# Performance work log

Hardware: AMD Instinct MI355X
Metric: run time of the kernel (lower is better)

The kernel has to match this reference:

```python
import jax, jax.numpy as jnp
from jax import lax

D_MODEL = 1024
BATCH = 16
SEQ = 2048
DEPTH = 1
DEC_BATCH = 8
DEC_SEQ = 64
PAST_LEN = 2048

CHUNK = 64
QUERY_BLOCK = 128
MIX_WIDTH = D_MODEL
RET_HEADS = 4
RET_HEAD_DIM = MIX_WIDTH // 2 // RET_HEADS
RET_WIDTH = RET_HEADS * RET_HEAD_DIM
RET_ROPE_THETA = 10000.0
ATT_HEADS = 8
ATT_HEAD_DIM = (MIX_WIDTH - RET_WIDTH) // ATT_HEADS
ATT_WIDTH = ATT_HEADS * ATT_HEAD_DIM
ATT_KV_HEADS = 2
ATT_ROT_DIM = ATT_HEAD_DIM // 4
ATT_ROPE_THETA = 500000.0
IDX_HEADS = 8
IDX_DIM = 64
IDX_ROT_DIM = IDX_DIM // 4
MAX_TOPK = 256
NORM_EPS = 1e-6
SPLIT_SIZES = (RET_WIDTH, RET_WIDTH, RET_WIDTH, RET_WIDTH,
               ATT_WIDTH, ATT_KV_HEADS * ATT_HEAD_DIM, ATT_KV_HEADS * ATT_HEAD_DIM, ATT_WIDTH,
               IDX_HEADS * IDX_DIM, IDX_DIM, IDX_HEADS)
D_IN = sum(SPLIT_SIZES)
SPLIT_POINTS = tuple(sum(SPLIT_SIZES[:i + 1]) for i in range(len(SPLIT_SIZES) - 1))


def rmsnorm(x, g):
    xf = x.astype(jnp.float32)
    r = lax.rsqrt(jnp.mean(xf * xf, axis=-1, keepdims=True) + NORM_EPS)
    return (xf * r).astype(x.dtype) * g


def rope(x, pos, rot_dim, theta):
    half = rot_dim // 2
    inv = jnp.power(theta, -jnp.arange(half, dtype=jnp.float32) / half)
    ang = pos.astype(jnp.float32)[:, None] * inv[None, :]
    cos = jnp.cos(ang)[None, :, None, :].astype(x.dtype)
    sin = jnp.sin(ang)[None, :, None, :].astype(x.dtype)
    x1 = x[..., :half]
    x2 = x[..., half:rot_dim]
    return jnp.concatenate([x1 * cos - x2 * sin, x2 * cos + x1 * sin, x[..., rot_dim:]], axis=-1)


def retention(q, k, v, s0):
    b, t, h, dk = q.shape
    dv = v.shape[-1]
    c = min(t, CHUNK)
    nc = t // c
    log_gamma = jnp.log1p(-jnp.exp2(-5.0 - jnp.arange(h, dtype=jnp.float32)))
    n = jnp.arange(c, dtype=jnp.float32)
    intra = jnp.exp(log_gamma[:, None, None] * jnp.abs(n[:, None] - n[None, :])).astype(q.dtype)
    to_end = jnp.exp(log_gamma[None, :] * (c - 1.0 - n)[:, None]).astype(q.dtype)
    from_start = jnp.exp(log_gamma[None, :] * (n + 1.0)[:, None]).astype(q.dtype)
    chunk_decay = jnp.exp(log_gamma * c)
    qc = q.reshape(b, nc, c, h, dk)
    kc = k.reshape(b, nc, c, h, dk)
    vc = v.reshape(b, nc, c, h, dv)
    scores = jnp.einsum('bcnhd,bcmhd->bchnm', qc, kc) * intra
    out = jnp.einsum('bchnm,bcmhe->bcnhe', scores, vc)
    kv = jnp.einsum('bcmhd,bcmhe->cbhde', kc * to_end[:, :, None], vc).astype(jnp.float32)

    def step(s, kv_c):
        return s * chunk_decay[None, :, None, None] + kv_c, s

    s_final, s_prev = lax.scan(step, s0.astype(jnp.float32), kv)
    out = out + jnp.einsum('bcnhd,cbhde->bcnhe', qc * from_start[:, :, None], s_prev.astype(q.dtype))
    return out.reshape(b, t, h, dv), s_final.astype(q.dtype)


def dsa_attend(q, qi, wi, qpos, k, v, ki, kpos, topk):
    b, nq, _, hd = q.shape
    logits = jax.nn.relu(jnp.einsum('bqhd,bld->bqhl', qi, ki))
    index = jnp.einsum('bqhl,bqh->bql', logits, wi).astype(jnp.float32)
    admissible = (kpos // CHUNK)[None, :] <= (qpos // CHUNK)[:, None]
    index = jnp.where(admissible[None], index, -jnp.inf)
    top_val, sel = lax.top_k(index, topk)
    valid = jnp.isfinite(top_val)
    gather = jax.vmap(lambda rows, idx: rows[idx])
    kg = gather(k, sel)
    vg = gather(v, sel)
    qg = q.reshape(b, nq, ATT_KV_HEADS, ATT_HEADS // ATT_KV_HEADS, hd)
    s = jnp.einsum('bqkgd,bqnkd->bqkgn', qg, kg).astype(jnp.float32) * (hd ** -0.5)
    s = jnp.where(valid[:, :, None, None, :], s, -jnp.inf)
    p = jax.nn.softmax(s, axis=-1).astype(v.dtype)
    o = jnp.einsum('bqkgn,bqnkd->bqkgd', p, vg)
    return o.reshape(b, nq, ATT_WIDTH)


def mixer_layer(x, pos, ret_state, past_k, past_v, past_ki, norm_g, w_in, ret_gn_g, w_out):
    b, t, _ = x.shape
    h = rmsnorm(x, norm_g)
    proj = jnp.einsum('btd,de->bte', h, w_in)
    rq, rk, rv, rg, aq, ak, av, ag, iq, ik, iw = jnp.split(proj, SPLIT_POINTS, axis=-1)

    rq = rope(rq.reshape(b, t, RET_HEADS, RET_HEAD_DIM), pos, RET_HEAD_DIM, RET_ROPE_THETA)
    rk = rope(rk.reshape(b, t, RET_HEADS, RET_HEAD_DIM), pos, RET_HEAD_DIM, RET_ROPE_THETA) * (RET_HEAD_DIM ** -0.5)
    rv = rv.reshape(b, t, RET_HEADS, RET_HEAD_DIM)
    ro, new_ret = retention(rq, rk, rv, ret_state)
    ro = rmsnorm(ro, ret_gn_g.reshape(RET_HEADS, RET_HEAD_DIM)).reshape(b, t, RET_WIDTH) * jax.nn.silu(rg)

    aq = rope(aq.reshape(b, t, ATT_HEADS, ATT_HEAD_DIM), pos, ATT_ROT_DIM, ATT_ROPE_THETA)
    ak = rope(ak.reshape(b, t, ATT_KV_HEADS, ATT_HEAD_DIM), pos, ATT_ROT_DIM, ATT_ROPE_THETA)
    av = av.reshape(b, t, ATT_KV_HEADS, ATT_HEAD_DIM)
    iq = rope(iq.reshape(b, t, IDX_HEADS, IDX_DIM), pos, IDX_ROT_DIM, ATT_ROPE_THETA)
    ik = rope(ik.reshape(b, t, 1, IDX_DIM), pos, IDX_ROT_DIM, ATT_ROPE_THETA)[:, :, 0]
    iw = iw * (IDX_HEADS ** -0.5 * IDX_DIM ** -0.5)

    if past_k is None:
        n_keys = t
        topk = min(MAX_TOPK, n_keys // 4)
        nb = t // QUERY_BLOCK

        def blocks(a):
            return a.reshape((b, nb, QUERY_BLOCK) + a.shape[2:]).swapaxes(0, 1)

        def attend_block(args):
            qb, qib, wib, posb = args
            return dsa_attend(qb, qib, wib, posb, ak, av, ik, pos, topk)

        ao = lax.map(attend_block, (blocks(aq), blocks(iq), blocks(iw), pos.reshape(nb, QUERY_BLOCK)))
        ao = ao.swapaxes(0, 1).reshape(b, t, ATT_WIDTH)
    else:
        n_keys = past_k.shape[1] + t
        topk = min(MAX_TOPK, n_keys // 4)
        k_all = jnp.concatenate([past_k, ak], axis=1)
        v_all = jnp.concatenate([past_v, av], axis=1)
        ki_all = jnp.concatenate([past_ki, ik], axis=1)
        kpos = jnp.arange(n_keys, dtype=jnp.int32)
        ao = dsa_attend(aq, iq, iw, pos, k_all, v_all, ki_all, kpos, topk)
    ao = ao * jax.nn.silu(ag)

    mix = jnp.einsum('bte,ed->btd', jnp.concatenate([ro, ao], axis=-1), w_out)
    return x + mix, new_ret, ak, av, ik


def setup_inputs(seed: int = 0) -> dict:
    key = jax.random.key(seed)
    ks = jax.random.split(key, 11)
    f32 = jnp.float32
    return {
        'x_prompt': jax.random.normal(ks[0], (BATCH, SEQ, D_MODEL), f32),
        'x_sample': jax.random.normal(ks[1], (DEC_BATCH, DEC_SEQ, D_MODEL), f32),
        'state_ret': 0.05 * jax.random.normal(ks[2], (DEPTH, DEC_BATCH, RET_HEADS, RET_HEAD_DIM, RET_HEAD_DIM), f32),
        'cache_k': jax.random.normal(ks[3], (DEPTH, DEC_BATCH, PAST_LEN, ATT_KV_HEADS, ATT_HEAD_DIM), f32),
        'cache_v': jax.random.normal(ks[4], (DEPTH, DEC_BATCH, PAST_LEN, ATT_KV_HEADS, ATT_HEAD_DIM), f32),
        'cache_kidx': jax.random.normal(ks[5], (DEPTH, DEC_BATCH, PAST_LEN, IDX_DIM), f32),
        'norm_g': 1.0 + 0.05 * jax.random.normal(ks[6], (DEPTH, D_MODEL), f32),
        'w_in': jax.random.normal(ks[7], (DEPTH, D_MODEL, D_IN), f32) * (D_MODEL ** -0.5),
        'ret_gn_g': 1.0 + 0.05 * jax.random.normal(ks[8], (DEPTH, RET_WIDTH), f32),
        'w_out': jax.random.normal(ks[9], (DEPTH, MIX_WIDTH, D_MODEL), f32) * (MIX_WIDTH ** -0.5),
        'final_g': 1.0 + 0.05 * jax.random.normal(ks[10], (D_MODEL,), f32),
    }


def reference(x_prompt, x_sample, state_ret, cache_k, cache_v, cache_kidx, norm_g, w_in, ret_gn_g, w_out, final_g):
    pos_p = jnp.arange(x_prompt.shape[1], dtype=jnp.int32)
    pos_s = PAST_LEN + jnp.arange(x_sample.shape[1], dtype=jnp.int32)
    xp = x_prompt
    xs = x_sample
    ret_p, k_p, v_p, ki_p = [], [], [], []
    ret_s, k_s, v_s, ki_s = [], [], [], []
    for l in range(DEPTH):
        zero_state = jnp.zeros((xp.shape[0], RET_HEADS, RET_HEAD_DIM, RET_HEAD_DIM), xp.dtype)
        xp, sp, kp, vp, ip = mixer_layer(xp, pos_p, zero_state, None, None, None,
                                         norm_g[l], w_in[l], ret_gn_g[l], w_out[l])
        xs, ss, kss, vss, iss = mixer_layer(xs, pos_s, state_ret[l], cache_k[l], cache_v[l], cache_kidx[l],
                                            norm_g[l], w_in[l], ret_gn_g[l], w_out[l])
        ret_p.append(sp); k_p.append(kp); v_p.append(vp); ki_p.append(ip)
        ret_s.append(ss); k_s.append(kss); v_s.append(vss); ki_s.append(iss)
    y_prompt = rmsnorm(xp, final_g)
    y_sample = rmsnorm(xs, final_g)
    return (y_prompt, y_sample,
            jnp.stack(ret_p), jnp.stack(k_p), jnp.stack(v_p), jnp.stack(ki_p),
            jnp.stack(ret_s), jnp.stack(k_s), jnp.stack(v_s), jnp.stack(ki_s))
```

## Files before the change

kernel.hip:

```cpp
#include <hip/hip_runtime.h>
#include <hip/hip_cooperative_groups.h>
#include <stdint.h>
#include <cstdio>
namespace cg = cooperative_groups;

typedef __attribute__((ext_vector_type(8))) short bf16x8;
typedef __attribute__((ext_vector_type(4))) short s16x4;
typedef __attribute__((ext_vector_type(16))) float f32x16;
typedef __attribute__((ext_vector_type(4))) float f32x4;
typedef unsigned short u16;
typedef unsigned long long u64;


#define DI __device__ __forceinline__
#define MFMA32(a, b, c) __builtin_amdgcn_mfma_f32_32x32x16_bf16((a), (b), (c), 0, 0, 0)
#define MFMA16(a, b, c) __builtin_amdgcn_mfma_f32_16x16x32_bf16((a), (b), (c), 0, 0, 0)

#define NTOK 33280
#define NPROMPT 32768
#define LDS_BYTES 163840
#define HALF_LDS 81920
#define LAS __attribute__((address_space(3)))
#define KPITCH 2116

struct Params {
  const float *x_p, *x_s, *state_ret, *cache_k, *cache_v, *cache_kidx, *norm_g, *w_in, *ret_gn_g, *w_out, *final_g;
  float* out;
  unsigned char* ws;
  DI u16* xb() const { return (u16*)(ws + 0ull); }
  DI float* kvT() const { return (float*)(ws + 0ull); }
  DI u16* WtIn() const { return (u16*)(ws + 136314880ull); }
  DI u16* WtOut() const { return (u16*)(ws + 144703488ull); }
  DI u16* qr() const { return (u16*)(ws + 146800640ull); }
  DI u16* kr() const { return (u16*)(ws + 180879360ull); }
  DI u16* sprevT() const { return (u16*)(ws + 214958080ull); }
  DI u16* qi() const { return (u16*)(ws + 214958080ull); }
  DI u16* krT() const { return (u16*)(ws + 249036800ull); }
  DI u16* vrT() const { return (u16*)(ws + 283115520ull); }
  DI u16* gate() const { return (u16*)(ws + 317194240ull); }
  DI u16* mix() const { return (u16*)(ws + 385351680ull); }
  DI u16* qa() const { return (u16*)(ws + 453509120ull); }
  DI u16* kaP() const { return (u16*)(ws + 487587840ull); }
  DI u16* kaS() const { return (u16*)(ws + 495976448ull); }
  DI u16* vaTP() const { return (u16*)(ws + 500301824ull); }
  DI u16* vaTS() const { return (u16*)(ws + 508690432ull); }
  DI u16* kiP() const { return (u16*)(ws + 513015808ull); }
  DI u16* kiS() const { return (u16*)(ws + 517210112ull); }
  DI float* rinv() const { return (float*)(ws + 519372800ull); }
  DI float* wi() const { return (float*)(ws + 519505920ull); }
  DI float* cosR() const { return (float*)(ws + 520570880ull); }
  DI float* sinR() const { return (float*)(ws + 521111552ull); }
  DI float* cosA() const { return (float*)(ws + 521652224ull); }
  DI float* sinA() const { return (float*)(ws + 521719808ull); }
  DI unsigned* bar() const { return (unsigned*)(ws + 530573312ull); }
  DI u64* maskbits() const { return (u64*)(ws + 521787392ull); }
};

#define OUT_Y 0
#define OUT_STP (34078720)
#define OUT_KP (OUT_STP + 1048576)
#define OUT_VP (OUT_KP + 4194304)
#define OUT_KIP (OUT_VP + 4194304)
#define OUT_STS (OUT_KIP + 2097152)
#define OUT_KS (OUT_STS + 524288)
#define OUT_VS (OUT_KS + 65536)
#define OUT_KIS (OUT_VS + 65536)

typedef __bf16 bf16x2_t __attribute__((ext_vector_type(2)));
typedef float f32x2_t __attribute__((ext_vector_type(2)));
typedef unsigned u32x4_t __attribute__((ext_vector_type(4)));
typedef unsigned u32x2_t __attribute__((ext_vector_type(2)));
DI unsigned pk2(float a, float b) { f32x2_t v = {a, b}; bf16x2_t r = __builtin_convertvector(v, bf16x2_t); return __builtin_bit_cast(unsigned, r); }
DI u16 f2bf(float x) { return (u16)(pk2(x, x) & 0xffffu); }
DI bf16x8 ldg8(const u16* p) { return *(const bf16x8*)p; }
DI s16x4 ldg4(const u16* p) { return *(const s16x4*)p; }
DI float siluf(float x) { return x * __builtin_amdgcn_rcpf(1.f + __builtin_amdgcn_exp2f(-1.4426950408889634f * x)); }
DI int lane_id() { return (int)__builtin_amdgcn_mbcnt_hi(~0u, __builtin_amdgcn_mbcnt_lo(~0u, 0u)); }
DI int crow(int reg, int hh) { return (reg & 3) + 8 * (reg >> 2) + 4 * hh; }
DI const float* xrow(const Params& p, int g) { return g < NPROMPT ? p.x_p + (size_t)g * 1024 : p.x_s + (size_t)(g - NPROMPT) * 1024; }
DI float log2gamma(int h) { return log1pf(-exp2f(-5.f - (float)h)) * 1.4426950408889634f; }
DI bf16x8 pack8(float a0, float a1, float a2, float a3, float a4, float a5, float a6, float a7) {
  u32x4_t v = {pk2(a0, a1), pk2(a2, a3), pk2(a4, a5), pk2(a6, a7)};
  return __builtin_bit_cast(bf16x8, v);
}
DI s16x4 pack4(f32x4 v) { u32x2_t o = {pk2(v[0], v[1]), pk2(v[2], v[3])}; return __builtin_bit_cast(s16x4, o); }
DI int wave_sum(int v) {
  v += __builtin_amdgcn_update_dpp(0, v, 0xB1, 0xf, 0xf, false);
  v += __builtin_amdgcn_update_dpp(0, v, 0x4E, 0xf, 0xf, false);
  v += __builtin_amdgcn_update_dpp(0, v, 0x124, 0xf, 0xf, false);
  v += __builtin_amdgcn_update_dpp(0, v, 0x128, 0xf, 0xf, false);
  return __builtin_amdgcn_readlane(v, 0) + __builtin_amdgcn_readlane(v, 16) + __builtin_amdgcn_readlane(v, 32) + __builtin_amdgcn_readlane(v, 48);
}
DI f32x16 zero16() { f32x16 z; for (int i = 0; i < 16; ++i) z[i] = 0.f; return z; }

#define XB_TMO      128
#define XB_XCNT(j)  (256  + 64 * (j))
#define XB_XSUB(j)  (1280 + 64 * (j))
#define XB_XGEN(j)  (2304 + 64 * (j))
#define XB_TOP      3328
#define XB_TOPGEN   3392
#define XB_WG(i)    (3456 + 64 * (i))
#define XCD_BAR_WORDS (3456 + 64 * 256)
#define XB_SPIN_CAP (1u << 18)
DI unsigned xb_ld(unsigned* p) { return __hip_atomic_load(p, __ATOMIC_RELAXED, __HIP_MEMORY_SCOPE_AGENT); }
DI unsigned xb_add(unsigned* p, unsigned v) { return __hip_atomic_fetch_add(p, v, __ATOMIC_RELAXED, __HIP_MEMORY_SCOPE_AGENT); }
DI unsigned xb_xcc_id() { return (unsigned)__builtin_amdgcn_s_getreg((3 << 11) | 20) & 0xFu; }
#define XB_SPIN(cond, bar) do { unsigned _sp = 0; while (cond) { __builtin_amdgcn_s_sleep(1); \
    if ((++_sp & 255u) == 0u) { if (xb_ld(&(bar)[XB_TMO])) break; if (_sp > XB_SPIN_CAP) { atomicAdd(&(bar)[XB_TMO], 1u); break; } } } } while (0)
DI void xcd_barrier_complete(unsigned* bar, unsigned x, unsigned& nloc, unsigned& nx) {
  const unsigned G = gridDim.x * gridDim.y * gridDim.z;
  unsigned sum, cnt, mine, sp = 0u;
  for (;;) {
    sum = 0u; cnt = 0u; mine = 0u;
#pragma unroll
    for (unsigned j = 0; j < 16; ++j) { const unsigned c = xb_ld(&bar[XB_XCNT(j)]); sum += c; cnt += (c > 0u) ? 1u : 0u; mine = (j == x) ? c : mine; }
    if (sum == G) break;
    __builtin_amdgcn_s_sleep(1);
    if ((++sp & 255u) == 0u) { if (xb_ld(&bar[XB_TMO])) break; if (sp > XB_SPIN_CAP) { atomicAdd(&bar[XB_TMO], 1u); break; } }
  }
  nloc = mine > 0u ? mine : 1u; nx = cnt > 0u ? cnt : 1u;
}
DI void xcd_barrier(unsigned* bar, int wave_id) {
  asm volatile("s_waitcnt vmcnt(0)" ::: "memory");
  __syncthreads();
  if (wave_id == 0 && lane_id() == 0) {
    __builtin_amdgcn_s_waitcnt(0);
    const unsigned x = xb_xcc_id();
    unsigned* slot = &bar[XB_WG(blockIdx.x)];
    unsigned nloc = xb_ld(slot), nx = xb_ld(slot + 1);
    if (nloc == 0u) { xcd_barrier_complete(bar, x, nloc, nx); __hip_atomic_store(slot, nloc, __ATOMIC_RELAXED, __HIP_MEMORY_SCOPE_AGENT); __hip_atomic_store(slot + 1, nx, __ATOMIC_RELAXED, __HIP_MEMORY_SCOPE_AGENT); }
    const unsigned old = xb_add(&bar[XB_XSUB(x)], 1u);
    const unsigned gen = old / nloc;
    if (old + 1u == (gen + 1u) * nloc) {
      __builtin_amdgcn_fence(__ATOMIC_RELEASE, "agent");
      asm volatile("s_waitcnt vmcnt(0)" ::: "memory");
      const unsigned og = xb_add(&bar[XB_TOP], 1u);
      const unsigned tg = og / nx;
      if (og + 1u == (tg + 1u) * nx) xb_add(&bar[XB_TOPGEN], 1u);
      else XB_SPIN(xb_ld(&bar[XB_TOPGEN]) == tg, bar);
      __builtin_amdgcn_fence(__ATOMIC_ACQUIRE, "agent");
      xb_add(&bar[XB_XGEN(x)], 1u);
      asm volatile("s_waitcnt vmcnt(0)" ::: "memory");
    } else {
      XB_SPIN(xb_ld(&bar[XB_XGEN(x)]) == gen, bar);
      __builtin_amdgcn_fence(__ATOMIC_ACQUIRE, "agent");
      asm volatile("s_waitcnt vmcnt(0)" ::: "memory");
    }
  }
  __syncthreads();
}

DI void phase_prep(const Params& p, int tid) {
  const int gt = blockIdx.x * 512 + tid, GT = gridDim.x * 512;
  const int lane = tid & 63;
  for (int row0 = (gt >> 6) * 2; row0 < NTOK; row0 += (GT >> 6) * 2) {
    f32x4 v[2][4];
#pragma unroll
    for (int rr = 0; rr < 2; ++rr) {
      const float* sp = xrow(p, row0 + rr);
#pragma unroll
      for (int i = 0; i < 4; ++i) v[rr][i] = *(const f32x4*)(sp + i * 256 + lane * 4);
    }
#pragma unroll
    for (int rr = 0; rr < 2; ++rr) {
      float ss = 0.f;
#pragma unroll
      for (int i = 0; i < 4; ++i) ss += v[rr][i][0] * v[rr][i][0] + v[rr][i][1] * v[rr][i][1] + v[rr][i][2] * v[rr][i][2] + v[rr][i][3] * v[rr][i][3];
#pragma unroll
      for (int o = 32; o >= 1; o >>= 1) ss += __shfl_xor(ss, o);
#pragma unroll
      for (int i = 0; i < 4; ++i) *(s16x4*)(p.xb() + (size_t)(row0 + rr) * 1024 + i * 256 + lane * 4) = pack4(v[rr][i]);
      if (lane == 0) p.rinv()[row0 + rr] = rsqrtf(ss * (1.f / 1024.f) + 1e-6f);
    }
  }
  for (int i = gt; i < 4096 * 128; i += GT) {
    int n = i & 4095, kg = i >> 12;
    int sc = n;
    if (n < 1024) { const int P = n & 127; sc = (n & ~127) + 64 * ((P >> 4) & 1) + 16 * (P >> 5) + (P & 15); }
    float a[8];
#pragma unroll
    for (int j = 0; j < 8; ++j) a[j] = (n < 3912) ? p.w_in[(size_t)(kg * 8 + j) * 3912 + sc] * p.norm_g[kg * 8 + j] : 0.f;
    *(bf16x8*)(p.WtIn() + (size_t)n * 1024 + kg * 8) = pack8(a[0], a[1], a[2], a[3], a[4], a[5], a[6], a[7]);
  }
  for (int i = gt; i < 1024 * 128; i += GT) {
    int n = i % 1024, kg = i / 1024;
    float a[8];
#pragma unroll
    for (int j = 0; j < 8; ++j) a[j] = p.w_out[(size_t)(kg * 8 + j) * 1024 + n];
    *(bf16x8*)(p.WtOut() + (size_t)n * 1024 + kg * 8) = pack8(a[0], a[1], a[2], a[3], a[4], a[5], a[6], a[7]);
  }
  for (int i = gt; i < 2112 * 64; i += GT) {
    int pos = i >> 6, k = i & 63;
    float inv = powf(10000.f, -(float)k / 64.f);
    float ang = (float)pos * inv;
    p.cosR()[i] = cosf(ang); p.sinR()[i] = sinf(ang);
  }
  for (int i = gt; i < 2112 * 8; i += GT) {
    int pos = i >> 3, k = i & 7;
    float inv = powf(500000.f, -(float)k / 8.f);
    float ang = (float)pos * inv;
    p.cosA()[i] = cosf(ang); p.sinA()[i] = sinf(ang);
  }
  for (int i = gt; i < 8 * 2048 * 2 * 8; i += GT) {
    int dg = i & 7, kvh = (i >> 3) & 1, t = (i >> 4) & 2047, b = i >> 15;
    const float* s = p.cache_k + ((size_t)(b * 2048 + t) * 2 + kvh) * 64 + dg * 8;
    *(bf16x8*)(p.kaS() + ((size_t)(b * 2 + kvh) * 2112 + t) * 64 + dg * 8) = pack8(s[0], s[1], s[2], s[3], s[4], s[5], s[6], s[7]);
  }
  for (int i = gt; i < 8 * 2 * 256 * 64; i += GT) {
    int d = i & 63, tg = (i >> 6) & 255, kvh = (i >> 14) & 1, b = i >> 15;
    float a[8];
#pragma unroll
    for (int j = 0; j < 8; ++j) a[j] = p.cache_v[((size_t)(b * 2048 + tg * 8 + j) * 2 + kvh) * 64 + d];
    *(bf16x8*)(p.vaTS() + ((size_t)(b * 2 + kvh) * 64 + d) * 2112 + tg * 8) = pack8(a[0], a[1], a[2], a[3], a[4], a[5], a[6], a[7]);
  }
  for (int i = gt; i < 8 * 2048 * 8; i += GT) {
    int dg = i & 7, t = (i >> 3) & 2047, b = i >> 14;
    const float* s = p.cache_kidx + (size_t)(b * 2048 + t) * 64 + dg * 8;
    *(bf16x8*)(p.kiS() + ((size_t)b * 2112 + t) * 64 + dg * 8) = pack8(s[0], s[1], s[2], s[3], s[4], s[5], s[6], s[7]);
  }
}

namespace pg8 {
constexpr int BM = 256, BK = 64, HALF = 128, HTB = HALF * BK * 2, STAGE_BYTES = 8 * HTB, NXCD = 8, WGM = 8;
DI int lds_byte(int r, int c) { const int st = (r >> 4) * 2 + (c >> 5), rr = r & 15, cc = c & 31, ob = rr * 64 + cc * 2; return st * 1024 + (ob ^ (((ob >> 9) & 1) << 5)); }
DI void stage_rc(int b, int& R, int& C) { const int st = b / 1024, sb = b % 1024, swz = sb ^ (((sb >> 9) & 1) << 5); R = (st >> 1) * 16 + swz / 64; C = (st & 1) * 32 + (swz % 64) / 2; }
struct Unit { int pm, pn; };
struct Gemm { const u16* A; const u16* Bt; int M, N, K; };
struct StaticOrder {
  int nM, nN, nwg, G, c; unsigned long long permtab;
  DI void init(int M, int N, int G_, int c_) { nM = M / BM; nN = N / BM; nwg = nM * nN; G = G_; c = c_; permtab = 0xFEDCBA9876543210ull; }
  DI bool next(int i, Unit& u) const {
    const long L = (long)i * G + c; if (L >= nwg) return false;
    int wgid = (int)L; { const int q = nwg / NXCD, r = nwg % NXCD, xcd = wgid % NXCD, off = wgid / NXCD; wgid = (xcd < r ? xcd * (q + 1) : r * (q + 1) + (xcd - r) * q) + off; }
    const int nig = WGM * nN, gid = wgid / nig, fm = gid * WGM, gsz = (nM - fm) < WGM ? (nM - fm) : WGM;
    u.pm = fm + ((wgid % nig) % gsz); u.pn = (int)((permtab >> (4 * ((wgid % nig) / gsz))) & 15ull); return true;
  }
};
template <class Epi>
DI void gemm_phase(LAS unsigned char* lds, const Gemm g, const StaticOrder& S, const Epi& E, int wave_id) {
  const int wid = wave_id; int lane = lane_id(); asm volatile("" : "+v"(lane)); const int tid = wid * 64 + lane;
  const int wr = wid >> 2, wc = wid & 3, fr = lane & 15, fq = lane >> 4;
  const int K = g.K, nt = K / BK;
  unsigned voffA[2], voffB[2];
#pragma unroll
  for (int i = 0; i < 2; ++i) { int R, C; stage_rc(tid * 16 + i * 8192, R, C); voffA[i] = (unsigned)(R * K + C) * 2u; voffB[i] = voffA[i]; }
  const size_t kstep = (size_t)(BK * 2);
  const size_t hstep = (size_t)HALF * K * 2;
  const size_t tstep = 2 * hstep;
  const unsigned ldsw = (unsigned)wid * 1024u;
  const int aoff = lds_byte(wr * 64 + fr, fq * 8), boff = lds_byte(wc * 32 + fr, fq * 8);
#define PG8_SA(b, h) (((b) * 2 + (h)) * HTB)
#define PG8_SB(b, h) ((4 + (b) * 2 + (h)) * HTB)
#define PG8_STAGE(bufoff, gbase, voff) do { _Pragma("unroll") for (int _i = 0; _i < 2; ++_i) \
    __builtin_amdgcn_global_load_lds((const unsigned*)((const char*)(gbase) + (voff)[_i]), (LAS unsigned*)(lds + (bufoff) + ldsw + _i * 8192), 16, 0, 0); } while (0)
#define PG8_LDA(dst, b, h) do { _Pragma("unroll") for (int m = 0; m < 4; ++m) _Pragma("unroll") for (int k = 0; k < 2; ++k) dst[m][k] = *(const LAS bf16x8*)(lds + PG8_SA(b, h) + aoff + m * 2048 + k * 1024); } while (0)
#define PG8_LDB(dst, b, h) do { _Pragma("unroll") for (int n = 0; n < 2; ++n) _Pragma("unroll") for (int k = 0; k < 2; ++k) dst[n][k] = *(const LAS bf16x8*)(lds + PG8_SB(b, h) + boff + n * 2048 + k * 1024); } while (0)
#define PG8_MMA(ai, bj, At, Bt) do { __builtin_amdgcn_s_setprio(1); _Pragma("unroll") for (int m = 0; m < 4; ++m) _Pragma("unroll") for (int n = 0; n < 2; ++n) _Pragma("unroll") for (int k = 0; k < 2; ++k) \
    acc[ai][bj][m][n] = __builtin_amdgcn_mfma_f32_16x16x32_bf16(Bt[n][k], At[m][k], acc[ai][bj][m][n], 0, 0, 0); __builtin_amdgcn_s_setprio(0); } while (0)
#define PG8_WAIT_V(n) asm volatile("s_waitcnt vmcnt(" #n ")" ::: "memory")
#define PG8_WAIT_L(n) asm volatile("s_waitcnt lgkmcnt(" #n ")" ::: "memory")
#define PG8_BAR __builtin_amdgcn_s_barrier()
#define PG8_SCHED __builtin_amdgcn_sched_barrier(0)
  Unit cur, nxt; int ui = 0;
  if (!S.next(0, cur)) return;
  f32x4 acc[2][2][4][2];
#pragma unroll
  for (int a = 0; a < 2; ++a)
#pragma unroll
    for (int b = 0; b < 2; ++b)
#pragma unroll
      for (int m = 0; m < 4; ++m)
#pragma unroll
        for (int n = 0; n < 2; ++n) acc[a][b][m][n] = (f32x4){0.f, 0.f, 0.f, 0.f};
  bf16x8 At[4][2], B0[2][2], B1[2][2];
  const char* cA = (const char*)g.A + (size_t)cur.pm * tstep; const char* cB = (const char*)g.Bt + (size_t)cur.pn * tstep;
  PG8_STAGE(PG8_SB(0, 0), cB, voffB); PG8_STAGE(PG8_SA(0, 0), cA, voffA); PG8_STAGE(PG8_SB(0, 1), cB + hstep, voffB); PG8_STAGE(PG8_SA(0, 1), cA + hstep, voffA);
  if (wr == 1) PG8_BAR;
  PG8_WAIT_V(4); PG8_BAR;
  PG8_STAGE(PG8_SB(1, 0), cB + kstep, voffB); PG8_STAGE(PG8_SA(1, 0), cA + kstep, voffA); PG8_STAGE(PG8_SB(1, 1), cB + hstep + kstep, voffB);
  PG8_WAIT_V(6); PG8_BAR;
  for (;;) {
    const bool has_next = S.next(ui + 1, nxt);
    const char* nA = has_next ? (const char*)g.A + (size_t)nxt.pm * tstep : cA; const char* nB = has_next ? (const char*)g.Bt + (size_t)nxt.pn * tstep : cB;
#ifndef REPK
#define REPK 1
#endif
    for (int rk = 0; rk < REPK; ++rk) {
    const char* nA2 = (rk == REPK - 1) ? nA : cA; const char* nB2 = (rk == REPK - 1) ? nB : cB;
    for (int t = 0; t < nt; t += 2) {
      const bool last = (t == nt - 2);
      const char* a1 = cA + (size_t)(t + 1) * kstep;
      const char* a2 = last ? nA2 : cA + (size_t)(t + 2) * kstep; const char* b2 = last ? nB2 : cB + (size_t)(t + 2) * kstep;
      const char* a3 = a2 + kstep; const char* b3 = b2 + kstep;
      PG8_LDB(B0, 0, 0); PG8_SCHED; PG8_LDA(At, 0, 0); PG8_STAGE(PG8_SA(1, 1), a1 + hstep, voffA);
      PG8_WAIT_L(8); PG8_BAR; PG8_WAIT_L(0); PG8_MMA(0, 0, At, B0); PG8_BAR; PG8_SCHED;
      PG8_LDB(B1, 0, 1); PG8_STAGE(PG8_SB(0, 0), b2, voffB);
      PG8_BAR; PG8_WAIT_L(0); PG8_MMA(0, 1, At, B1); PG8_BAR;
      PG8_LDA(At, 0, 1); PG8_STAGE(PG8_SA(0, 0), a2, voffA);
      PG8_BAR; PG8_WAIT_L(0); PG8_MMA(1, 0, At, B0); PG8_BAR; PG8_SCHED;
      PG8_STAGE(PG8_SB(0, 1), b2 + hstep, voffB);
      PG8_WAIT_V(6); PG8_BAR; PG8_MMA(1, 1, At, B1); PG8_BAR;
      PG8_LDB(B0, 1, 0); PG8_SCHED; PG8_LDA(At, 1, 0); PG8_STAGE(PG8_SA(0, 1), a2 + hstep, voffA);
      PG8_WAIT_L(8); PG8_BAR; PG8_WAIT_L(0); PG8_MMA(0, 0, At, B0); PG8_BAR; PG8_SCHED;
      PG8_LDB(B1, 1, 1); PG8_STAGE(PG8_SB(1, 0), b3, voffB);
      PG8_BAR; PG8_WAIT_L(0); PG8_MMA(0, 1, At, B1); PG8_BAR;
      PG8_LDA(At, 1, 1); PG8_STAGE(PG8_SA(1, 0), a3, voffA);
      PG8_BAR; PG8_WAIT_L(0); PG8_MMA(1, 0, At, B0); PG8_BAR; PG8_SCHED;
      PG8_STAGE(PG8_SB(1, 1), b3 + hstep, voffB);
      PG8_WAIT_V(6); PG8_BAR; PG8_MMA(1, 1, At, B1); PG8_BAR;
    }
    }
    {
      Unit eu = cur; int ewr = wr, ewc = wc; int el = lane_id();
      asm volatile("" : "+s"(eu.pm), "+s"(eu.pn), "+s"(ewr), "+s"(ewc), "+v"(el));
      int efr = el & 15, efq = el >> 4;
#ifndef REPEPI
#define REPEPI 1
#endif
      for (int re = 0; re < REPEPI; ++re) E(acc, eu, ewr, ewc, efr, efq, re);
    }
    if (!has_next) break;
#pragma unroll
    for (int a = 0; a < 2; ++a)
#pragma unroll
      for (int b = 0; b < 2; ++b)
#pragma unroll
        for (int m = 0; m < 4; ++m)
#pragma unroll
          for (int n = 0; n < 2; ++n) acc[a][b][m][n] = (f32x4){0.f, 0.f, 0.f, 0.f};
    cur = nxt; cA = nA; cB = nB; ++ui;
  }
  PG8_WAIT_V(0);
  if (wr == 0) PG8_BAR;
  PG8_BAR;
// ... 306 lines not shown
      const bool sel = (key[j] > prefix) || (eq && rank < rneed);
      const u64 sm = __ballot(sel);
      if (lane == j) { wlo = (int)(unsigned)sm; whi = (int)(unsigned)(sm >> 32); }
      running += __popcll(em);
    }
  }
  if (lane < nj) dst[lane] = ((u64)(unsigned)whi << 32) | (u64)(unsigned)wlo;
}

DI void idx_item(const Params& p, unsigned char* lds, int tid, bool samp, int b, int grp) {
  const int lane = tid & 63, w = tid >> 6;
  const int t0 = grp * 16;
  int L, g0; const u16* ki;
  if (!samp) { const int c = t0 >> 6; L = (c + 1) * 64; g0 = b * 2048 + t0; ki = p.kiP() + (size_t)b * 2048 * 64; }
  else { L = 2112; g0 = NPROMPT + b * 64 + t0; ki = p.kiS() + (size_t)b * 2112 * 64; }
  const int nj = L >> 6;
  if (L <= 256) {
    for (int qq = 0; qq < 4; ++qq) {
      const int q = w * 4 + qq;
      if (lane < nj) p.maskbits()[(size_t)(g0 + q) * 33 + lane] = ~0ull;
    }
    return;
  }
  u16* keys = (u16*)lds;
#ifndef REPMF
#define REPMF 1
#endif
#ifndef REPSEL
#define REPSEL 1
#endif
#ifndef REPKV
#define REPKV 1
#endif
  for (int rmf = 0; rmf < REPMF; ++rmf) {
    const int qn = lane & 15, quad = lane >> 4;
    bf16x8 qf[8][2];
    float wv[8];
#pragma unroll
    for (int h = 0; h < 8; ++h) {
      qf[h][0] = ldg8(p.qi() + (size_t)(g0 + qn) * 512 + h * 64 + quad * 8);
      qf[h][1] = ldg8(p.qi() + (size_t)(g0 + qn) * 512 + h * 64 + 32 + quad * 8);
      wv[h] = p.wi()[(size_t)(g0 + qn) * 8 + h];
    }
    bf16x8 A0[4], A1[4], N0[4], N1[4];
#pragma unroll
    for (int i = 0; i < 4; ++i) {
      const int kt = w + 4 * i;
      A0[i] = ldg8(ki + (size_t)(kt * 16 + qn) * 64 + quad * 8);
      A1[i] = ldg8(ki + (size_t)(kt * 16 + qn) * 64 + 32 + quad * 8);
    }
    for (int base = 0; base < nj; base += 4) {
#pragma unroll
      for (int i = 0; i < 4; ++i) {
        const int t = min(base + 4 + i, nj - 1);
        const int kt = w + 4 * t;
        N0[i] = ldg8(ki + (size_t)(kt * 16 + qn) * 64 + quad * 8);
        N1[i] = ldg8(ki + (size_t)(kt * 16 + qn) * 64 + 32 + quad * 8);
      }
#pragma unroll
      for (int i = 0; i < 4; ++i) {
        const int t = base + i;
        if (t < nj) {
          const int kt = w + 4 * t;
          float idx[4] = {0.f, 0.f, 0.f, 0.f};
#pragma unroll
          for (int h = 0; h < 8; ++h) {
            f32x4 acc = {0.f, 0.f, 0.f, 0.f};
            acc = MFMA16(A0[i], qf[h][0], acc);
            acc = MFMA16(A1[i], qf[h][1], acc);
#pragma unroll
            for (int e = 0; e < 4; ++e) idx[e] += fmaxf(acc[e], 0.f) * wv[h];
          }
          s16x4 kv;
#pragma unroll
          for (int e = 0; e < 4; ++e) {
            _Float16 hv = (_Float16)idx[e];
            u16 bits = __builtin_bit_cast(u16, hv);
            kv[e] = (short)((bits & 0x8000) ? (u16)~bits : (u16)(bits | 0x8000));
          }
          *(s16x4*)(keys + qn * KPITCH + kt * 16 + quad * 4) = kv;
        }
      }
#pragma unroll
      for (int i = 0; i < 4; ++i) { A0[i] = N0[i]; A1[i] = N1[i]; }
    }
  }
  __syncthreads();
  for (int qq = 0; qq < 4 * REPSEL; ++qq) {
    const int q = w * 4 + (qq & 3);
    const u16* krow = keys + q * KPITCH;
    u64* dst = p.maskbits() + (size_t)(g0 + q) * 33;
    if (nj <= 8) select_query<8>(krow, nj, lane, dst);
    else if (nj <= 16) select_query<16>(krow, nj, lane, dst);
    else if (nj <= 24) select_query<24>(krow, nj, lane, dst);
    else select_query<33>(krow, nj, lane, dst);
  }
  __syncthreads();
}

DI void scan_item(const Params& p, int item, int tid) {
  if (item < 1024) {
    const int bh = item >> 4, slab = item & 15;
    const int idx = slab * 1024 + tid * 4;
    const int h = bh & 3;
    const float cd = exp2f(64.f * log2gamma(h));
    f32x4 s = {0.f, 0.f, 0.f, 0.f};
    for (int c0 = 0; c0 < 32; c0 += 8) {
      f32x4 kvb[8];
#pragma unroll
      for (int i = 0; i < 8; ++i) kvb[i] = *(const f32x4*)(p.kvT() + (size_t)(bh * 32 + c0 + i) * 16384 + idx);
#pragma unroll
      for (int i = 0; i < 8; ++i) {
        *(s16x4*)(p.sprevT() + (size_t)(bh * 32 + c0 + i) * 16384 + idx) = pack4(s);
        s = s * cd + kvb[i];
      }
    }
    const int e = idx >> 7, d = idx & 127;
    float* o = p.out + OUT_STP + (size_t)bh * 16384;
#pragma unroll
    for (int j = 0; j < 4; ++j) o[(d + j) * 128 + e] = s[j];
  } else {
    const int it = item - 1024;
    const int bh = it >> 4, slab = it & 15;
    const int idx = slab * 1024 + tid * 4;
    const int h = bh & 3;
    const float cd = exp2f(64.f * log2gamma(h));
    const int e = idx >> 7, d = idx & 127;
    const float* s0 = p.state_ret + (size_t)bh * 16384;
    f32x4 s;
#pragma unroll
    for (int j = 0; j < 4; ++j) s[j] = s0[(d + j) * 128 + e];
    const size_t base = (size_t)(2048 + bh) * 16384 + idx;
    s16x4 o = pack4(s);
    *(s16x4*)(p.sprevT() + base) = o;
    f32x4 kv = *(const f32x4*)(p.kvT() + base);
    s = s * cd + kv;
    float* oo = p.out + OUT_STS + (size_t)bh * 16384;
#pragma unroll
    for (int j = 0; j < 4; ++j) oo[(d + j) * 128 + e] = s[j];
  }
}

DI void attn_item(const Params& p, unsigned char* lds, int tid, bool samp, int b, int c, int kvh, int qh) {
  const int lane = tid & 63, w = tid >> 6, r = lane & 31, hh = lane >> 5;
  const int T = samp ? 2112 : 2048;
  const int nkt = samp ? 33 : c + 1;
  const int g0 = (samp ? NPROMPT + b * 64 : b * 2048 + c * 64) + qh * 32;
  const u16* K = samp ? p.kaS() + (size_t)(b * 2 + kvh) * 2112 * 64 : p.kaP() + (size_t)(b * 2 + kvh) * 2048 * 64;
  const u16* VT = samp ? p.vaTS() + (size_t)(b * 2 + kvh) * 64 * 2112 : p.vaTP() + (size_t)(b * 2 + kvh) * 64 * 2048;
  const int head = kvh * 4 + w;
  u16* Ks = (u16*)lds;
  u16* Vs = Ks + 64 * 72;
  u64* mL = (u64*)(lds + 2 * 9216);
  for (int i = tid; i < 32 * 33; i += 256) mL[i] = p.maskbits()[(size_t)g0 * 33 + i];
  bf16x8 qf[4];
#pragma unroll
  for (int ks = 0; ks < 4; ++ks) qf[ks] = ldg8(p.qa() + (size_t)(g0 + r) * 512 + head * 64 + ks * 16 + hh * 8);
  f32x16 O[2];
  O[0] = zero16(); O[1] = zero16();
  float mrun = -1e30f, lrun = 0.f;
  const int lrow = tid >> 3, lch = tid & 7;
  bf16x8 pk0, pk1, pv0, pv1, nk0, nk1, nv0, nv1;
  pk0 = ldg8(K + (size_t)(lrow)*64 + lch * 8);
  pk1 = ldg8(K + (size_t)(lrow + 32) * 64 + lch * 8);
  pv0 = ldg8(VT + (size_t)(lrow)*T + lch * 8);
  pv1 = ldg8(VT + (size_t)(lrow + 32) * T + lch * 8);
  nk0 = pk0; nk1 = pk1; nv0 = pv0; nv1 = pv1;
  if (nkt > 1) {
    nk0 = ldg8(K + (size_t)(64 + lrow) * 64 + lch * 8);
    nk1 = ldg8(K + (size_t)(64 + lrow + 32) * 64 + lch * 8);
    nv0 = ldg8(VT + (size_t)(lrow)*T + 64 + lch * 8);
    nv1 = ldg8(VT + (size_t)(lrow + 32) * T + 64 + lch * 8);
  }
  for (int kt = 0; kt < nkt; ++kt) {
    __syncthreads();
    *(bf16x8*)(Ks + lrow * 72 + lch * 8) = pk0;
    *(bf16x8*)(Ks + (lrow + 32) * 72 + lch * 8) = pk1;
    *(bf16x8*)(Vs + lrow * 72 + lch * 8) = pv0;
    *(bf16x8*)(Vs + (lrow + 32) * 72 + lch * 8) = pv1;
    __syncthreads();
    pk0 = nk0; pk1 = nk1; pv0 = nv0; pv1 = nv1;
    if (kt + 2 < nkt) {
      nk0 = ldg8(K + (size_t)((kt + 2) * 64 + lrow) * 64 + lch * 8);
      nk1 = ldg8(K + (size_t)((kt + 2) * 64 + lrow + 32) * 64 + lch * 8);
      nv0 = ldg8(VT + (size_t)(lrow)*T + (kt + 2) * 64 + lch * 8);
      nv1 = ldg8(VT + (size_t)(lrow + 32) * T + (kt + 2) * 64 + lch * 8);
    }
    f32x16 S[2];
#pragma unroll
    for (int st = 0; st < 2; ++st) {
      S[st] = zero16();
#pragma unroll
      for (int ks = 0; ks < 4; ++ks) {
        bf16x8 kf = *(const bf16x8*)(Ks + (st * 32 + r) * 72 + ks * 16 + hh * 8);
        S[st] = MFMA32(kf, qf[ks], S[st]);
      }
    }
    const u64 W = mL[r * 33 + kt];
    const int wl = (int)(((unsigned)W) >> (4 * hh)), wh = (int)(((unsigned)(W >> 32)) >> (4 * hh));
    float mx = fmaxf(S[0][0], S[1][0]);
#pragma unroll
    for (int i = 1; i < 16; ++i) mx = fmaxf(mx, fmaxf(S[0][i], S[1][i]));
    mx = fmaxf(mx, __shfl_xor(mx, 32));
    const float mn = fmaxf(mrun, mx);
    const float alpha = __builtin_amdgcn_exp2f(mrun - mn);
    const bool resc = __any(mn != mrun);
    mrun = mn;
    float ls = 0.f;
#pragma unroll
    for (int st = 0; st < 2; ++st)
#pragma unroll
      for (int i = 0; i < 16; ++i) {
        const int keep = __builtin_amdgcn_sbfe(st ? wh : wl, (i & 3) + 8 * (i >> 2), 1);
        const float pvv = __int_as_float(__float_as_int(__builtin_amdgcn_exp2f(S[st][i] - mn)) & keep);
        S[st][i] = pvv;
        ls += pvv;
      }
    lrun = lrun * alpha + ls;
    if (resc) {
#pragma unroll
      for (int dt = 0; dt < 2; ++dt)
#pragma unroll
        for (int i = 0; i < 16; ++i) O[dt][i] *= alpha;
    }
#pragma unroll
    for (int st = 0; st < 2; ++st)
#pragma unroll
      for (int s2 = 0; s2 < 2; ++s2) {
        bf16x8 pf = pack8(S[st][8 * s2 + 0], S[st][8 * s2 + 1], S[st][8 * s2 + 2], S[st][8 * s2 + 3],
                          S[st][8 * s2 + 4], S[st][8 * s2 + 5], S[st][8 * s2 + 6], S[st][8 * s2 + 7]);
#pragma unroll
        for (int dt = 0; dt < 2; ++dt) {
          s16x4 lo = *(const s16x4*)(Vs + (dt * 32 + r) * 72 + st * 32 + 16 * s2 + 4 * hh);
          s16x4 hi = *(const s16x4*)(Vs + (dt * 32 + r) * 72 + st * 32 + 16 * s2 + 8 + 4 * hh);
          bf16x8 vf = __builtin_shufflevector(lo, hi, 0, 1, 2, 3, 4, 5, 6, 7);
          O[dt] = MFMA32(vf, pf, O[dt]);
        }
      }
  }
  {
    float lt = lrun + __shfl_xor(lrun, 32);
    const float inv = 1.f / lt;
    const u16* grow = p.gate() + (size_t)(g0 + r) * 1024 + 512 + head * 64;
    u16* mrow = p.mix() + (size_t)(g0 + r) * 1024 + 512 + head * 64;
    s16x4 gvv[2][4];
#pragma unroll
    for (int dt = 0; dt < 2; ++dt)
#pragma unroll
      for (int q4 = 0; q4 < 4; ++q4) gvv[dt][q4] = *(const s16x4*)(grow + dt * 32 + 8 * q4 + 4 * hh);
#pragma unroll
    for (int dt = 0; dt < 2; ++dt)
#pragma unroll
      for (int q4 = 0; q4 < 4; ++q4) {
        const int d = dt * 32 + 8 * q4 + 4 * hh;
        f32x4 of;
#pragma unroll
        for (int j = 0; j < 4; ++j) {
          const float gf = __uint_as_float(((unsigned)(u16)gvv[dt][q4][j]) << 16);
          of[j] = O[dt][q4 * 4 + j] * inv * gf;
        }
        *(s16x4*)(mrow + d) = pack4(of);
      }
  }
  __syncthreads();
}

DI void ret_out_item(const Params& p, unsigned char* lds, int item, int tid) {
  const int lane = tid & 63, w = tid >> 6, r = lane & 31, hh = lane >> 5;
  int bh, c, T, g0; const u16* vT;
  if (item < 2048) { bh = item >> 5; c = item & 31; T = 2048; g0 = (bh >> 2) * 2048 + c * 64; vT = p.vrT() + (size_t)bh * 128 * 2048; }
  else { bh = item - 2048; c = 0; T = 64; g0 = NPROMPT + (bh >> 2) * 64; vT = p.vrT() + (size_t)64 * 128 * 2048 + (size_t)bh * 128 * 64; }
  const int h = bh & 3;
  const float l2g = log2gamma(h);
  const int nt = w & 1, eh = w >> 1;
  const int n = nt * 32 + r;
  bf16x8 qf[8];
#pragma unroll
  for (int ks = 0; ks < 8; ++ks) qf[ks] = ldg8(p.qr() + (size_t)(g0 + n) * 512 + h * 128 + ks * 16 + hh * 8);
  bf16x8 pf[2][2];
#pragma unroll
  for (int mt = 0; mt < 2; ++mt) {
    f32x16 S = zero16();
#pragma unroll
    for (int ks = 0; ks < 8; ++ks) {
      bf16x8 kf = ldg8(p.kr() + (size_t)(g0 + mt * 32 + r) * 512 + h * 128 + ks * 16 + hh * 8);
      S = MFMA32(kf, qf[ks], S);
    }
#pragma unroll
    for (int i = 0; i < 16; ++i) {
      const int m = mt * 32 + crow(i, hh);
      const int dd = n > m ? n - m : m - n;
      S[i] *= exp2f((float)dd * l2g);
    }
    pf[mt][0] = pack8(S[0], S[1], S[2], S[3], S[4], S[5], S[6], S[7]);
    pf[mt][1] = pack8(S[8], S[9], S[10], S[11], S[12], S[13], S[14], S[15]);
  }
  const float fs = exp2f((float)(n + 1) * l2g);
  const u16* sp = p.sprevT() + (size_t)item * 16384;
  f32x16 tot[2];
  float ss = 0.f;
#pragma unroll
  for (int et = 0; et < 2; ++et) {
    const int e = (2 * eh + et) * 32 + r;
    f32x16 Oi = zero16(), X = zero16();
#pragma unroll
    for (int mt = 0; mt < 2; ++mt)
#pragma unroll
      for (int s2 = 0; s2 < 2; ++s2) {
        const u16* vp = vT + (size_t)e * T + c * 64 + mt * 32 + 16 * s2 + 4 * hh;
        s16x4 lo = ldg4(vp), hi = ldg4(vp + 8);
        bf16x8 vf = __builtin_shufflevector(lo, hi, 0, 1, 2, 3, 4, 5, 6, 7);
        Oi = MFMA32(vf, pf[mt][s2], Oi);
      }
#pragma unroll
    for (int ks = 0; ks < 8; ++ks) {
      bf16x8 sf = ldg8(sp + (size_t)e * 128 + ks * 16 + hh * 8);
      X = MFMA32(sf, qf[ks], X);
    }
#pragma unroll
    for (int i = 0; i < 16; ++i) { const float t = Oi[i] + X[i] * fs; tot[et][i] = t; ss += t * t; }
  }
  ss += __shfl_xor(ss, 32);
  float* red = (float*)lds;
  __syncthreads();
  if (hh == 0) red[w * 32 + r] = ss;
  __syncthreads();
  const float tsum = red[w * 32 + r] + red[(w ^ 2) * 32 + r];
  const float rinv = rsqrtf(tsum * (1.f / 128.f) + 1e-6f);
  const u16* grow = p.gate() + (size_t)(g0 + n) * 1024 + h * 128;
  u16* mrow = p.mix() + (size_t)(g0 + n) * 1024 + h * 128;
  s16x4 gvv[2][4];
  f32x4 ggv[2][4];
#pragma unroll
  for (int et = 0; et < 2; ++et)
#pragma unroll
    for (int q4 = 0; q4 < 4; ++q4) {
      const int e = (2 * eh + et) * 32 + 8 * q4 + 4 * hh;
      gvv[et][q4] = *(const s16x4*)(grow + e);
      ggv[et][q4] = *(const f32x4*)(p.ret_gn_g + h * 128 + e);
    }
#pragma unroll
  for (int et = 0; et < 2; ++et)
#pragma unroll
    for (int q4 = 0; q4 < 4; ++q4) {
      const int e = (2 * eh + et) * 32 + 8 * q4 + 4 * hh;
      f32x4 of;
#pragma unroll
      for (int j = 0; j < 4; ++j) {
        const float gf = __uint_as_float(((unsigned)(u16)gvv[et][q4][j]) << 16);
        of[j] = tot[et][q4 * 4 + j] * rinv * ggv[et][q4][j] * gf;
      }
      *(s16x4*)(mrow + e) = pack4(of);
    }
}

DI void phase_final(const Params& p, int tid) {
  const int gt = blockIdx.x * 512 + tid, GT = gridDim.x * 512;
  const int lane = tid & 63;
  for (int row0 = (gt >> 6) * 2; row0 < NTOK; row0 += (GT >> 6) * 2) {
    f32x4 v[2][4];
    s16x4 zz[2][4];
#pragma unroll
    for (int rr = 0; rr < 2; ++rr) {
      const float* xr = xrow(p, row0 + rr);
      const u16* zr = p.gate() + (size_t)(row0 + rr) * 1024;
#pragma unroll
      for (int i = 0; i < 4; ++i) { v[rr][i] = *(const f32x4*)(xr + i * 256 + lane * 4); zz[rr][i] = *(const s16x4*)(zr + i * 256 + lane * 4); }
    }
    f32x4 g[4];
#pragma unroll
    for (int i = 0; i < 4; ++i) g[i] = *(const f32x4*)(p.final_g + i * 256 + lane * 4);
#pragma unroll
    for (int rr = 0; rr < 2; ++rr) {
      float ss = 0.f;
#pragma unroll
      for (int i = 0; i < 4; ++i) {
#pragma unroll
        for (int j = 0; j < 4; ++j) v[rr][i][j] += __uint_as_float(((unsigned)(u16)zz[rr][i][j]) << 16);
        ss += v[rr][i][0] * v[rr][i][0] + v[rr][i][1] * v[rr][i][1] + v[rr][i][2] * v[rr][i][2] + v[rr][i][3] * v[rr][i][3];
      }
#pragma unroll
      for (int o = 32; o >= 1; o >>= 1) ss += __shfl_xor(ss, o);
      const float rv = rsqrtf(ss * (1.f / 1024.f) + 1e-6f);
      float* y = p.out + OUT_Y + (size_t)(row0 + rr) * 1024;
#pragma unroll
      for (int i = 0; i < 4; ++i) *(f32x4*)(y + i * 256 + lane * 4) = v[rr][i] * rv * g[i];
    }
  }
}

#ifndef REP0
#define REP0 1
#endif
#ifndef REP1
#define REP1 1
#endif
#ifndef REP2
#define REP2 1
#endif
#ifndef REP3
#define REP3 1
#endif
#ifndef REP4
#define REP4 1
#endif
#ifndef REP5
#define REP5 1
#endif
__global__ void __launch_bounds__(512, 2) fwd_megakernel(Params p) {
  __shared__ __attribute__((aligned(16))) unsigned char lds[LDS_BYTES];
  cg::grid_group grid = cg::this_grid();
  const int wave_id = __builtin_amdgcn_readfirstlane((int)threadIdx.x >> 6);
#define FRESH_TID() int tid = wave_id * 64 + lane_id(); asm volatile("" : "+v"(tid)); const int half = tid >> 8, htid = tid & 255; unsigned char* ldsh = lds + half * HALF_LDS; (void)htid; (void)ldsh;
  if (p.out == nullptr) grid.sync();
  if (wave_id == 0 && lane_id() == 0) (void)xb_add(&p.bar()[XB_XCNT(xb_xcc_id())], 1u);
  for (int rep = 0; rep < REP0; ++rep) {
  { FRESH_TID(); phase_prep(p, tid); }
  xcd_barrier(p.bar(), wave_id);
  }
  for (int rep = 0; rep < REP1; ++rep) {
  {
    FRESH_TID();
    pg8::Gemm g; g.A = p.xb(); g.Bt = p.WtIn(); g.M = NTOK; g.N = 4096; g.K = 1024;
    pg8::StaticOrder S; S.init(g.M, g.N, (int)gridDim.x, (int)blockIdx.x); S.permtab = 0xEFBCD87694105A32ull;
    Epi1 E; E.p = p; E.hl0 = (LAS unsigned char*)lds + pg8::STAGE_BYTES;
    pg8::gemm_phase<Epi1>((LAS unsigned char*)lds, g, S, E, wave_id);
  }
  xcd_barrier(p.bar(), wave_id);
  }
  for (int rep = 0; rep < REP2; ++rep) {
  {
    FRESH_TID();
    for (int it0 = blockIdx.x * 2; it0 < 2080 + 2080; it0 += gridDim.x * 2) {
      const int it = it0 + half;
      int ht = htid; asm volatile("" : "+v"(ht));
      if (it < 2080) {
        const bool samp = it < 32;
        const int j = it - 32;
        const int c = 31 - (j >> 6);
        const int b = samp ? (it >> 2) : ((j & 63) >> 2);
        const int grp = samp ? (it & 3) : (c * 4 + (j & 3));
        idx_item(p, ldsh, ht, samp, b, grp);
      } else { for (int rkv = 0; rkv < REPKV; ++rkv) ret_kv_item(p, it - 2080, ht); }
    }
  }
  xcd_barrier(p.bar(), wave_id);
  }
  for (int rep = 0; rep < REP3; ++rep) {
  {
    FRESH_TID();
    for (int it0 = blockIdx.x * 2; it0 < 1056 + 1536; it0 += gridDim.x * 2) {
      const int it = it0 + half;
      int ht = htid; asm volatile("" : "+v"(ht));
      if (it < 1056) {
        const bool samp = it < 32;
        const int j = it - 32;
        int c = samp ? 0 : 31 - (j >> 6);
        int b = samp ? (it >> 2) : ((j & 63) >> 2);
        int kvh = (it >> 1) & 1;
        if (!samp && gridDim.x == 256) {
          const int jb = (j >> 1) & 255, rnd = j >> 9;
          const int xcd = jb & 7, ii = jb >> 3;
          b = 2 * xcd + (ii & 1); kvh = (ii >> 1) & 1; c = 31 - rnd * 8 - (ii >> 2);
        }
        attn_item(p, ldsh, ht, samp, b, c, kvh, it & 1);
      } else scan_item(p, it - 1056, ht);
    }
  }
  xcd_barrier(p.bar(), wave_id);
  }
  for (int rep = 0; rep < REP4; ++rep) {
// ... 60 lines not shown
```

Measured before the change: 1.150 ms.

## Batch global loads ahead of MFMA loops and parallelize barrier setup across a wave

The retention output item now issues all K, V and state-fragment global loads up front into register arrays, with sched_barriers placed so the loads overlap instead of sitting serialized inside the MFMA loops. The attention mask copy is unrolled into clamped batched loads. The weight-transpose prep loop drops its conditional load in favour of a clamped index times a mask. The grid barrier's first-call discovery reads the 16 per-XCD counters in parallel across the lanes of wave 0 instead of serially in one lane. Together these raise memory-level parallelism, at the cost of higher register pressure and possible occupancy loss.

```diff
diff --git a/kernel.hip b/kernel.hip
--- a/kernel.hip
+++ b/kernel.hip
@@ -107,44 +107,51 @@
 DI unsigned xb_xcc_id() { return (unsigned)__builtin_amdgcn_s_getreg((3 << 11) | 20) & 0xFu; }
 #define XB_SPIN(cond, bar) do { unsigned _sp = 0; while (cond) { __builtin_amdgcn_s_sleep(1); \
     if ((++_sp & 255u) == 0u) { if (xb_ld(&(bar)[XB_TMO])) break; if (_sp > XB_SPIN_CAP) { atomicAdd(&(bar)[XB_TMO], 1u); break; } } } } while (0)
-DI void xcd_barrier_complete(unsigned* bar, unsigned x, unsigned& nloc, unsigned& nx) {
-  const unsigned G = gridDim.x * gridDim.y * gridDim.z;
-  unsigned sum, cnt, mine, sp = 0u;
-  for (;;) {
-    sum = 0u; cnt = 0u; mine = 0u;
-#pragma unroll
-    for (unsigned j = 0; j < 16; ++j) { const unsigned c = xb_ld(&bar[XB_XCNT(j)]); sum += c; cnt += (c > 0u) ? 1u : 0u; mine = (j == x) ? c : mine; }
-    if (sum == G) break;
-    __builtin_amdgcn_s_sleep(1);
-    if ((++sp & 255u) == 0u) { if (xb_ld(&bar[XB_TMO])) break; if (sp > XB_SPIN_CAP) { atomicAdd(&bar[XB_TMO], 1u); break; } }
-  }
-  nloc = mine > 0u ? mine : 1u; nx = cnt > 0u ? cnt : 1u;
-}
 DI void xcd_barrier(unsigned* bar, int wave_id) {
   asm volatile("s_waitcnt vmcnt(0)" ::: "memory");
   __syncthreads();
-  if (wave_id == 0 && lane_id() == 0) {
-    __builtin_amdgcn_s_waitcnt(0);
+  if (wave_id == 0) {
+    const int lane = lane_id();
     const unsigned x = xb_xcc_id();
     unsigned* slot = &bar[XB_WG(blockIdx.x)];
-    unsigned nloc = xb_ld(slot), nx = xb_ld(slot + 1);
-    if (nloc == 0u) { xcd_barrier_complete(bar, x, nloc, nx); __hip_atomic_store(slot, nloc, __ATOMIC_RELAXED, __HIP_MEMORY_SCOPE_AGENT); __hip_atomic_store(slot + 1, nx, __ATOMIC_RELAXED, __HIP_MEMORY_SCOPE_AGENT); }
-    const unsigned old = xb_add(&bar[XB_XSUB(x)], 1u);
-    const unsigned gen = old / nloc;
-    if (old + 1u == (gen + 1u) * nloc) {
-      __builtin_amdgcn_fence(__ATOMIC_RELEASE, "agent");
-      asm volatile("s_waitcnt vmcnt(0)" ::: "memory");
-      const unsigned og = xb_add(&bar[XB_TOP], 1u);
-      const unsigned tg = og / nx;
-      if (og + 1u == (tg + 1u) * nx) xb_add(&bar[XB_TOPGEN], 1u);
-      else XB_SPIN(xb_ld(&bar[XB_TOPGEN]) == tg, bar);
-      __builtin_amdgcn_fence(__ATOMIC_ACQUIRE, "agent");
-      xb_add(&bar[XB_XGEN(x)], 1u);
-      asm volatile("s_waitcnt vmcnt(0)" ::: "memory");
-    } else {
-      XB_SPIN(xb_ld(&bar[XB_XGEN(x)]) == gen, bar);
-      __builtin_amdgcn_fence(__ATOMIC_ACQUIRE, "agent");
-      asm volatile("s_waitcnt vmcnt(0)" ::: "memory");
+    unsigned nloc = 0u, nx = 0u;
+    if (lane < 2) nloc = xb_ld(slot + lane);
+    nx = (unsigned)__builtin_amdgcn_readlane((int)nloc, 1);
+    nloc = (unsigned)__builtin_amdgcn_readlane((int)nloc, 0);
+    if (nloc == 0u) {
+      const unsigned G = gridDim.x * gridDim.y * gridDim.z;
+      unsigned sp = 0u, c = 0u;
+      for (;;) {
+        c = (lane < 16) ? xb_ld(&bar[XB_XCNT(lane)]) : 0u;
+        const unsigned sum = (unsigned)wave_sum((int)c);
+        if (sum == G) break;
+        __builtin_amdgcn_s_sleep(1);
+        if ((++sp & 255u) == 0u) { if (xb_ld(&bar[XB_TMO])) break; if (sp > XB_SPIN_CAP) { if (lane == 0) atomicAdd(&bar[XB_TMO], 1u); break; } }
+      }
+      nx = (unsigned)__popcll(__ballot(c > 0u));
+      nloc = (unsigned)__builtin_amdgcn_readlane((int)c, (int)x);
+      nloc = nloc > 0u ? nloc : 1u; nx = nx > 0u ? nx : 1u;
+      if (lane == 0) { __hip_atomic_store(slot, nloc, __ATOMIC_RELAXED, __HIP_MEMORY_SCOPE_AGENT); __hip_atomic_store(slot + 1, nx, __ATOMIC_RELAXED, __HIP_MEMORY_SCOPE_AGENT); }
+    }
+    if (lane == 0) {
+      __builtin_amdgcn_s_waitcnt(0);
+      const unsigned old = xb_add(&bar[XB_XSUB(x)], 1u);
+      const unsigned gen = old / nloc;
+      if (old + 1u == (gen + 1u) * nloc) {
+        __builtin_amdgcn_fence(__ATOMIC_RELEASE, "agent");
+        asm volatile("s_waitcnt vmcnt(0)" ::: "memory");
+        const unsigned og = xb_add(&bar[XB_TOP], 1u);
+        const unsigned tg = og / nx;
+        if (og + 1u == (tg + 1u) * nx) xb_add(&bar[XB_TOPGEN], 1u);
+        else XB_SPIN(xb_ld(&bar[XB_TOPGEN]) == tg, bar);
+        __builtin_amdgcn_fence(__ATOMIC_ACQUIRE, "agent");
+        xb_add(&bar[XB_XGEN(x)], 1u);
+        asm volatile("s_waitcnt vmcnt(0)" ::: "memory");
+      } else {
+        XB_SPIN(xb_ld(&bar[XB_XGEN(x)]) == gen, bar);
+        __builtin_amdgcn_fence(__ATOMIC_ACQUIRE, "agent");
+        asm volatile("s_waitcnt vmcnt(0)" ::: "memory");
+      }
     }
   }
   __syncthreads();
@@ -178,8 +185,9 @@
     int sc = n;
     if (n < 1024) { const int P = n & 127; sc = (n & ~127) + 64 * ((P >> 4) & 1) + 16 * (P >> 5) + (P & 15); }
     float a[8];
-#pragma unroll
-    for (int j = 0; j < 8; ++j) a[j] = (n < 3912) ? p.w_in[(size_t)(kg * 8 + j) * 3912 + sc] * p.norm_g[kg * 8 + j] : 0.f;
+    const float vmask = (n < 3912) ? 1.f : 0.f; const int scc = (sc < 3912) ? sc : 3911;
+#pragma unroll
+    for (int j = 0; j < 8; ++j) a[j] = p.w_in[(size_t)(kg * 8 + j) * 3912 + scc] * p.norm_g[kg * 8 + j] * vmask;
     *(bf16x8*)(p.WtIn() + (size_t)n * 1024 + kg * 8) = pack8(a[0], a[1], a[2], a[3], a[4], a[5], a[6], a[7]);
   }
   for (int i = gt; i < 1024 * 128; i += GT) {
@@ -792,7 +800,13 @@
   u16* Ks = (u16*)lds;
   u16* Vs = Ks + 64 * 72;
   u64* mL = (u64*)(lds + 2 * 9216);
-  for (int i = tid; i < 32 * 33; i += 256) mL[i] = p.maskbits()[(size_t)g0 * 33 + i];
+  {
+    u64 mv[5];
+#pragma unroll
+    for (int i = 0; i < 5; ++i) { const int ix = tid + 256 * i; mv[i] = p.maskbits()[(size_t)g0 * 33 + (ix < 32 * 33 ? ix : 32 * 33 - 1)]; }
+#pragma unroll
+    for (int i = 0; i < 5; ++i) { const int ix = tid + 256 * i; if (ix < 32 * 33) mL[ix] = mv[i]; }
+  }
   bf16x8 qf[4];
 #pragma unroll
   for (int ks = 0; ks < 4; ++ks) qf[ks] = ldg8(p.qa() + (size_t)(g0 + r) * 512 + head * 64 + ks * 16 + hh * 8);
@@ -914,17 +928,22 @@
   const float l2g = log2gamma(h);
   const int nt = w & 1, eh = w >> 1;
   const int n = nt * 32 + r;
-  bf16x8 qf[8];
+  bf16x8 qf[8], kf[8];
 #pragma unroll
   for (int ks = 0; ks < 8; ++ks) qf[ks] = ldg8(p.qr() + (size_t)(g0 + n) * 512 + h * 128 + ks * 16 + hh * 8);
+#pragma unroll
+  for (int ks = 0; ks < 8; ++ks) kf[ks] = ldg8(p.kr() + (size_t)(g0 + r) * 512 + h * 128 + ks * 16 + hh * 8);
+  __builtin_amdgcn_sched_barrier(0);
   bf16x8 pf[2][2];
 #pragma unroll
   for (int mt = 0; mt < 2; ++mt) {
     f32x16 S = zero16();
 #pragma unroll
-    for (int ks = 0; ks < 8; ++ks) {
-      bf16x8 kf = ldg8(p.kr() + (size_t)(g0 + mt * 32 + r) * 512 + h * 128 + ks * 16 + hh * 8);
-      S = MFMA32(kf, qf[ks], S);
+    for (int ks = 0; ks < 8; ++ks) S = MFMA32(kf[ks], qf[ks], S);
+    if (mt == 0) {
+#pragma unroll
+      for (int ks = 0; ks < 8; ++ks) kf[ks] = ldg8(p.kr() + (size_t)(g0 + 32 + r) * 512 + h * 128 + ks * 16 + hh * 8);
+      __builtin_amdgcn_sched_barrier(0);
     }
 #pragma unroll
     for (int i = 0; i < 16; ++i) {
@@ -939,24 +958,34 @@
   const u16* sp = p.sprevT() + (size_t)item * 16384;
   f32x16 tot[2];
   float ss = 0.f;
+  s16x4 vlo[2][2][2], vhi[2][2][2];
+#pragma unroll
+  for (int et = 0; et < 2; ++et)
+#pragma unroll
+    for (int mt = 0; mt < 2; ++mt)
+#pragma unroll
+      for (int s2 = 0; s2 < 2; ++s2) {
+        const u16* vp = vT + (size_t)((2 * eh + et) * 32 + r) * T + c * 64 + mt * 32 + 16 * s2 + 4 * hh;
+        vlo[et][mt][s2] = ldg4(vp); vhi[et][mt][s2] = ldg4(vp + 8);
+      }
+  __builtin_amdgcn_sched_barrier(0);
 #pragma unroll
   for (int et = 0; et < 2; ++et) {
     const int e = (2 * eh + et) * 32 + r;
+    bf16x8 sf[8];
+#pragma unroll
+    for (int ks = 0; ks < 8; ++ks) sf[ks] = ldg8(sp + (size_t)e * 128 + ks * 16 + hh * 8);
+    __builtin_amdgcn_sched_barrier(0);
     f32x16 Oi = zero16(), X = zero16();
 #pragma unroll
     for (int mt = 0; mt < 2; ++mt)
 #pragma unroll
       for (int s2 = 0; s2 < 2; ++s2) {
-        const u16* vp = vT + (size_t)e * T + c * 64 + mt * 32 + 16 * s2 + 4 * hh;
-        s16x4 lo = ldg4(vp), hi = ldg4(vp + 8);
-        bf16x8 vf = __builtin_shufflevector(lo, hi, 0, 1, 2, 3, 4, 5, 6, 7);
+        bf16x8 vf = __builtin_shufflevector(vlo[et][mt][s2], vhi[et][mt][s2], 0, 1, 2, 3, 4, 5, 6, 7);
         Oi = MFMA32(vf, pf[mt][s2], Oi);
       }
 #pragma unroll
-    for (int ks = 0; ks < 8; ++ks) {
-      bf16x8 sf = ldg8(sp + (size_t)e * 128 + ks * 16 + hh * 8);
-      X = MFMA32(sf, qf[ks], X);
-    }
+    for (int ks = 0; ks < 8; ++ks) X = MFMA32(sf[ks], qf[ks], X);
 #pragma unroll
     for (int i = 0; i < 16; ++i) { const float t = Oi[i] + X[i] * fs; tot[et][i] = t; ss += t * t; }
   }
```

Measured after the change: 1.126 ms. 2.1% less time.
